# Kernel optimization log

Measured on AMD Instinct MI355X. Metric: run time of the kernel, lower is better.

## Reference

```python
import jax
import jax.numpy as jnp
from jax import lax

D_MODEL = 1024
BATCH = 4
SEQ = 4096
DEPTH = 4
DEC_BATCH = 128
DEC_SEQ = 4

MIX_WIDTH = D_MODEL
HEAD_DIM = 64
ATTN_WIDTH = D_MODEL // 2
N_HEADS = ATTN_WIDTH // HEAD_DIM
N_KV_HEADS = 2
GQA_GROUP = N_HEADS // N_KV_HEADS
KV_WIDTH = N_KV_HEADS * HEAD_DIM
WINDOW = 128
BLOCK_Q = 128
RWKV_WIDTH = D_MODEL // 4
RWKV_HEAD = 64
RWKV_HEADS = RWKV_WIDTH // RWKV_HEAD
LORA_W = 64
LORA_A = 64
LORA_G = 128
RWKV_PROJ = 3 * RWKV_WIDTH + LORA_W + LORA_A + LORA_G
LRU_WIDTH = D_MODEL // 4
LRU_BLOCKS = 4
LRU_BLOCK = LRU_WIDTH // LRU_BLOCKS
CONV_W = 4
LRU_C = 8.0
IN_COLS = ATTN_WIDTH + 2 * KV_WIDTH + RWKV_PROJ + 2 * LRU_WIDTH
IN_SPLITS = (ATTN_WIDTH, ATTN_WIDTH + KV_WIDTH, ATTN_WIDTH + 2 * KV_WIDTH,
             ATTN_WIDTH + 2 * KV_WIDTH + RWKV_PROJ, ATTN_WIDTH + 2 * KV_WIDTH + RWKV_PROJ + LRU_WIDTH)
RWKV_SPLITS = (RWKV_WIDTH, 2 * RWKV_WIDTH, 3 * RWKV_WIDTH, 3 * RWKV_WIDTH + LORA_W,
               3 * RWKV_WIDTH + LORA_W + LORA_A)
D_FF = -(-(8 * D_MODEL) // (3 * 256)) * 256
PLE_DIM = 256
RMS_EPS = 1e-6
GN_EPS = 64e-5


def rmsnorm(x, g):
    xf = x.astype(jnp.float32)
    y = xf * lax.rsqrt(jnp.mean(xf * xf, -1, keepdims=True) + RMS_EPS)
    return (y * g.astype(jnp.float32)).astype(x.dtype)


def _sink_probs(s, sink, mask):
    s = jnp.where(mask, s, -jnp.inf)
    m = jnp.maximum(jnp.max(s, -1, keepdims=True), sink)
    e = jnp.exp(s - m)
    return e / (jnp.sum(e, -1, keepdims=True) + jnp.exp(sink - m))


def swa_prompt(q, k, v, sinks):
    b, t = q.shape[:2]
    nb = t // BLOCK_Q
    qb = q.reshape(b, nb, BLOCK_Q, N_KV_HEADS, GQA_GROUP, HEAD_DIM)
    kb = k.reshape(b, nb, BLOCK_Q, N_KV_HEADS, HEAD_DIM)
    vb = v.reshape(b, nb, BLOCK_Q, N_KV_HEADS, HEAD_DIM)
    pad = ((0, 0), (1, 0), (0, 0), (0, 0), (0, 0))
    k_ext = jnp.concatenate([jnp.pad(kb[:, :-1], pad), kb], axis=2)
    v_ext = jnp.concatenate([jnp.pad(vb[:, :-1], pad), vb], axis=2)
    s = jnp.einsum('bnqhgd,bnkhd->bhgnqk', qb, k_ext,
                   preferred_element_type=jnp.float32) * (HEAD_DIM ** -0.5)
    qi = jnp.arange(BLOCK_Q)[:, None] + BLOCK_Q
    kj = jnp.arange(2 * BLOCK_Q)[None, :]
    d = qi - kj
    blk = jnp.arange(nb)[:, None, None]
    mask = (d >= 0) & (d <= WINDOW) & ((blk > 0) | (kj >= BLOCK_Q))
    sink = sinks.astype(jnp.float32).reshape(N_KV_HEADS, GQA_GROUP)[None, :, :, None, None, None]
    p = _sink_probs(s, sink, mask)
    o = jnp.einsum('bhgnqk,bnkhd->bnqhgd', p.astype(v.dtype), v_ext)
    return o.reshape(b, t, ATTN_WIDTH)


def swa_sample(q, k, v, ck, cv, sinks):
    b, tn = q.shape[:2]
    k_all = jnp.concatenate([ck.astype(k.dtype), k], axis=1)
    v_all = jnp.concatenate([cv.astype(v.dtype), v], axis=1)
    qg = q.reshape(b, tn, N_KV_HEADS, GQA_GROUP, HEAD_DIM)
    s = jnp.einsum('bqhgd,bkhd->bhgqk', qg, k_all,
                   preferred_element_type=jnp.float32) * (HEAD_DIM ** -0.5)
    d = (jnp.arange(tn)[:, None] + WINDOW) - jnp.arange(WINDOW + tn)[None, :]
    mask = (d >= 0) & (d <= WINDOW)
    sink = sinks.astype(jnp.float32).reshape(N_KV_HEADS, GQA_GROUP)[None, :, :, None, None]
    p = _sink_probs(s, sink, mask)
    o = jnp.einsum('bhgqk,bkhd->bqhgd', p.astype(v.dtype), v_all)
    return o.reshape(b, tn, ATTN_WIDTH), k_all[:, tn:], v_all[:, tn:]


def rwkv7_mix(proj, shift0, wkv0, lw):
    b, t = proj.shape[:2]
    f32 = jnp.float32
    prev = jnp.concatenate([shift0[:, None].astype(proj.dtype), proj[:, :-1]], axis=1)
    xs = proj + (prev - proj) * lw['rwkv_mu']
    r, k, v, xw, xa, xg = jnp.split(xs, RWKV_SPLITS, axis=-1)
    w_log = -jax.nn.softplus(-(lw['rwkv_w0'] + jnp.tanh(xw) @ lw['rwkv_w_up']).astype(f32)) - 0.5
    decay = jnp.exp(-jnp.exp(w_log))
    a = jax.nn.sigmoid((lw['rwkv_a0'] + xa @ lw['rwkv_a_up']).astype(f32))
    g = (jax.nn.sigmoid(xg) @ lw['rwkv_g_up']).astype(f32)

    def heads(z):
        return z.astype(f32).reshape(b, t, RWKV_HEADS, RWKV_HEAD)

    kk = heads(k * lw['rwkv_k_k'])
    kk = kk * lax.rsqrt(jnp.maximum(jnp.sum(kk * kk, -1, keepdims=True), 1e-24))
    k2 = k.astype(f32) * (1.0 + (a - 1.0) * lw['rwkv_k_a'].astype(f32))
    r_h, k_h, v_h, w_h, a_h = heads(r), heads(k2), heads(v), heads(decay), heads(a)

    def step(S, inp):
        r_t, w_t, k_t, v_t, kk_t, b_t = inp
        S = (S * w_t[:, :, None, :]
             - jnp.einsum('bhvk,bhk->bhv', S, kk_t)[..., None] * b_t[:, :, None, :]
             + v_t[..., None] * k_t[:, :, None, :])
        return S, jnp.einsum('bhvk,bhk->bhv', S, r_t)

    seq = tuple(jnp.moveaxis(z, 1, 0) for z in (r_h, w_h, k_h, v_h, kk, kk * a_h))
    wkv, y = lax.scan(step, wkv0.astype(f32), seq)
    y = jnp.moveaxis(y, 0, 1)
    mean = jnp.mean(y, -1, keepdims=True)
    var = jnp.mean(jnp.square(y - mean), -1, keepdims=True)
    y = (y - mean) * lax.rsqrt(var + GN_EPS)
    y = y.reshape(b, t, RWKV_WIDTH) * lw['rwkv_ln_w'] + lw['rwkv_ln_b']
    bonus = jnp.sum(r_h * k_h * lw['rwkv_r_k'].astype(f32), -1, keepdims=True) * v_h
    y = y + bonus.reshape(b, t, RWKV_WIDTH)
    return (y * g).astype(proj.dtype), proj[:, -1], wkv


def rglru_mix(xb, gb, conv0, h0, lw):
    b, t = xb.shape[:2]
    f32 = jnp.float32
    ext = jnp.concatenate([conv0.astype(xb.dtype), xb], axis=1)
    xc = lw['lru_conv_b'] + sum(ext[:, j:j + t] * lw['lru_conv_w'][j] for j in range(CONV_W))
    xh = xc.reshape(b, t, LRU_BLOCKS, LRU_BLOCK)
    r = jax.nn.sigmoid((jnp.einsum('bthi,hij->bthj', xh, lw['lru_w_a']).reshape(b, t, LRU_WIDTH)
                        + lw['lru_b_a']).astype(f32))
    i = jax.nn.sigmoid((jnp.einsum('bthi,hij->bthj', xh, lw['lru_w_i']).reshape(b, t, LRU_WIDTH)
                        + lw['lru_b_i']).astype(f32))
    log_a = LRU_C * r * jax.nn.log_sigmoid(lw['lru_L'].astype(f32))
    a = jnp.exp(log_a)
    u = jnp.sqrt(-jnp.expm1(2.0 * log_a)) * (i * xc.astype(f32))
    u = u.at[:, 0].add(a[:, 0] * h0.astype(f32))

    def combine(c1, c2):
        a1, b1 = c1
        a2, b2 = c2
        return a1 * a2, a2 * b1 + b2

    _, h = lax.associative_scan(combine, (a, u), axis=1)
    out = (h * jax.nn.gelu(gb.astype(f32))).astype(xb.dtype)
    return out, ext[:, -(CONV_W - 1):], h[:, -1]


def _layer(x, p, st, lw, sample):
    b, t = x.shape[:2]
    ck, cv, sh0, wkv0, conv0, h0 = st
    h = rmsnorm(x, lw['norm_mix_pre'])
    proj = h @ lw['w_in'] + lw['b_in']
    q, k, v, pb, xb, gb = jnp.split(proj, IN_SPLITS, axis=-1)
    q = q.reshape(b, t, N_HEADS, HEAD_DIM)
    k = k.reshape(b, t, N_KV_HEADS, HEAD_DIM)
    v = v.reshape(b, t, N_KV_HEADS, HEAD_DIM)
    if sample:
        o_a, nk, nv = swa_sample(q, k, v, ck, cv, lw['attn_sinks'])
    else:
        o_a = swa_prompt(q, k, v, lw['attn_sinks'])
        nk, nv = k[:, -WINDOW:], v[:, -WINDOW:]
    o_b, nsh, nwkv = rwkv7_mix(pb, sh0, wkv0, lw)
    o_c, nconv, nh = rglru_mix(xb, gb, conv0, h0, lw)
    mix = jnp.concatenate([o_a, o_b, o_c], axis=-1) @ lw['w_out'] + lw['b_out']
    x = x + rmsnorm(mix, lw['norm_mix_post'])
    f = rmsnorm(x, lw['norm_ffn_pre'])
    f = (jax.nn.silu(f @ lw['ffn_w_gate']) * (f @ lw['ffn_w_up'])) @ lw['ffn_w_down']
    x = x + rmsnorm(f, lw['norm_ffn_post'])
    x = x + jax.nn.sigmoid(x @ lw['ple_gate_w']) * (p @ lw['ple_w'])
    return x, (nk, nv, nsh, nwkv, nconv, nh)


def setup_inputs(seed: int = 0) -> dict:
    key = jax.random.key(seed)
    ks = jax.random.split(key, 64)
    cnt = iter(range(64))

    def nrm(shape, scale):
        return jax.random.normal(ks[next(cnt)], shape, jnp.float32) * scale

    def unif(shape, lo, hi):
        return jax.random.uniform(ks[next(cnt)], shape, jnp.float32, lo, hi)

    def gain(shape):
        return 1.0 + nrm(shape, 0.05)

    L = DEPTH
    inp = {}
    inp['x_prompt'] = nrm((BATCH, SEQ, D_MODEL), 1.0)
    inp['x_sample'] = nrm((DEC_BATCH, DEC_SEQ, D_MODEL), 1.0)
    inp['cache_k'] = nrm((L, DEC_BATCH, WINDOW, N_KV_HEADS, HEAD_DIM), 1.0)
    inp['cache_v'] = nrm((L, DEC_BATCH, WINDOW, N_KV_HEADS, HEAD_DIM), 1.0)
    inp['state_shift'] = nrm((L, DEC_BATCH, RWKV_PROJ), 1.0)
    inp['state_wkv'] = nrm((L, DEC_BATCH, RWKV_HEADS, RWKV_HEAD, RWKV_HEAD), 0.3)
    inp['state_conv'] = nrm((L, DEC_BATCH, CONV_W - 1, LRU_WIDTH), 1.0)
    inp['state_lru'] = nrm((L, DEC_BATCH, LRU_WIDTH), 0.5)
    inp['p_prompt'] = nrm((L, BATCH, SEQ, PLE_DIM), 1.0)
    inp['p_sample'] = nrm((L, DEC_BATCH, DEC_SEQ, PLE_DIM), 1.0)
    inp['norm_mix_pre'] = gain((L, D_MODEL))
    inp['norm_mix_post'] = gain((L, D_MODEL))
    inp['norm_ffn_pre'] = gain((L, D_MODEL))
    inp['norm_ffn_post'] = gain((L, D_MODEL))
    inp['w_in'] = nrm((L, D_MODEL, IN_COLS), D_MODEL ** -0.5)
    inp['b_in'] = nrm((L, IN_COLS), 0.02)
    inp['attn_sinks'] = nrm((L, N_HEADS), 1.0)
    inp['rwkv_mu'] = unif((L, RWKV_PROJ), 0.0, 1.0)
    inp['rwkv_w0'] = nrm((L, RWKV_WIDTH), 1.0)
    inp['rwkv_w_up'] = nrm((L, LORA_W, RWKV_WIDTH), 0.1)
    inp['rwkv_a0'] = nrm((L, RWKV_WIDTH), 0.5)
    inp['rwkv_a_up'] = nrm((L, LORA_A, RWKV_WIDTH), 0.1)
    inp['rwkv_g_up'] = nrm((L, LORA_G, RWKV_WIDTH), LORA_G ** -0.5)
    inp['rwkv_k_k'] = 0.85 + nrm((L, RWKV_WIDTH), 0.05)
    inp['rwkv_k_a'] = gain((L, RWKV_WIDTH))
    inp['rwkv_r_k'] = nrm((L, RWKV_HEADS, RWKV_HEAD), 0.1)
# ... rest of the reference not shown
```

## Files before the change

kernel.hip:

```cpp
#include <hip/hip_runtime.h>
#include <hip/hip_cooperative_groups.h>
#include <cstdio>
#include <cstdint>
#include <cstddef>
#include <cmath>
namespace cg = cooperative_groups;
namespace pg8 {
#define PG8_LAS __attribute__((address_space(3)))
typedef unsigned short bf16_t;
typedef short bf16x8 __attribute__((ext_vector_type(8)));
typedef float f32x4 __attribute__((ext_vector_type(4)));
typedef unsigned u32x4 __attribute__((ext_vector_type(4)));
constexpr int BM = 256, BK = 64, HALF = 128, HTB = HALF * BK * 2  , STAGE_BYTES = 8 * HTB, NXCD = 8, WGM = 8;

__host__ __device__ __forceinline__ int lds_byte(int r, int c) { const int st = (r >> 4) * 2 + (c >> 5), rr = r & 15, cc = c & 31, ob = rr * 64 + cc * 2; return st * 1024 + (ob ^ (((ob >> 9) & 1) << 5)); }
__host__ __device__ __forceinline__ void stage_rc(int b, int& R, int& C) { const int st = b / 1024, sb = b % 1024, swz = sb ^ (((sb >> 9) & 1) << 5); R = (st >> 1) * 16 + swz / 64; C = (st & 1) * 32 + (swz % 64) / 2; }
__host__ __device__ __forceinline__ int perm32(int rho) { const int n = rho >> 4, i = rho & 15; return 8 * (i >> 2) + 4 * n + (i & 3); }

struct Unit { int pm, pn; };
struct Gemm { const bf16_t* A; const bf16_t* Bt; int M, N, K; };

struct StaticOrder {
    int nM, nN, nwg, G, c;
    __host__ __device__ void init(int M, int N, int G_, int c_) { nM = M / BM; nN = N / BM; nwg = nM * nN; G = G_; c = c_; }
// ... 184 lines not shown
constexpr size_t O_WIN = 0, O_W2 = O_WIN + SZ_WIN, O_WOUT = O_W2 + SZ_W2, O_WGU = O_WOUT + SZ_WOUT, O_WD = O_WGU + SZ_WGU, O_WPG = O_WD + SZ_WD,
                 O_WP = O_WPG + SZ_WPG, WL = O_WP + SZ_WP;
constexpr size_t WS_W = 1u << 20, SZ_PBL = (size_t)M * PLE * 2, WS_PB = WS_W + NL * WL, SZ_ACT = (size_t)M * DM * 2, WS_HN = WS_PB + NL * SZ_PBL,
                 WS_R1 = WS_HN + SZ_ACT, SZ_R1 = (size_t)M * INC * 2, WS_R2 = WS_R1 + SZ_R1, SZ_F256 = (size_t)M * 256 * 4, WS_R3 = WS_R2 + 7 * SZ_F256,
                 WS_END = WS_R3 + 3 * SZ_F256;
static_assert(WL % 256 == 0 && SZ_R1 >= (size_t)M * DM * 4 && 7 * SZ_F256 >= (size_t)M * DFF * 2, "ws map");

constexpr size_t OUT_Y = 0, OUT_KP = (size_t)M * DM, OUT_VP = OUT_KP + (size_t)NL * NBP * 128 * 128, OUT_SHP = OUT_VP + (size_t)NL * NBP * 128 * 128,
                 OUT_WKVP = OUT_SHP + (size_t)NL * NBP * 1024, OUT_CVP = OUT_WKVP + (size_t)NL * NBP * 4 * 4096, OUT_LRP = OUT_CVP + (size_t)NL * NBP * 768,
                 OUT_KS = OUT_LRP + (size_t)NL * NBP * 256, OUT_VS = OUT_KS + (size_t)NL * DB * 128 * 128, OUT_SHS = OUT_VS + (size_t)NL * DB * 128 * 128,
                 OUT_WKVS = OUT_SHS + (size_t)NL * DB * 1024, OUT_CVS = OUT_WKVS + (size_t)NL * DB * 4 * 4096, OUT_LRS = OUT_CVS + (size_t)NL * DB * 768,
                 OUT_END = OUT_LRS + (size_t)NL * DB * 256;

enum { I_XP = 0, I_XS, I_CK, I_CV, I_SSH, I_SWKV, I_SCV, I_SLRU, I_PP, I_PS, I_NMPRE, I_NMPOST, I_NFPRE, I_NFPOST, I_WIN, I_BIN, I_SINK, I_MU, I_W0, I_WUP,
       I_A0, I_AUP, I_GUP, I_KK, I_KA, I_RK, I_LNW, I_LNB, I_CW, I_CB, I_WA, I_BA, I_WI, I_BI, I_L, I_WOUT, I_BOUT, I_WG, I_WU, I_WDN, I_PW, I_PGW, N_IN };

__device__ __forceinline__ unsigned f2bf(float f) { unsigned u = __float_as_uint(f); return (u + 0x7fffu + ((u >> 16) & 1u)) >> 16; }
__device__ __forceinline__ unsigned pk2(float lo, float hi) { return f2bf(lo) | (f2bf(hi) << 16); }
__device__ __forceinline__ float bflo(unsigned w) { return __uint_as_float(w << 16); }
__device__ __forceinline__ float bfhi(unsigned w) { return __uint_as_float(w & 0xffff0000u); }
__device__ __forceinline__ float bf1(bf16 b) { return __uint_as_float((unsigned)b << 16); }
__device__ __forceinline__ f32x4 ld_bf4(const bf16* p) { const u32x2 w = *(const u32x2*)p; return (f32x4){bflo(w.x), bfhi(w.x), bflo(w.y), bfhi(w.y)}; }
__device__ __forceinline__ void st_bf4(bf16* p, f32x4 v) { u32x2 w; w.x = pk2(v.x, v.y); w.y = pk2(v.z, v.w); *(u32x2*)p = w; }
__device__ __forceinline__ float sigm(float x) { return 1.f / (1.f + __expf(-x)); }
__device__ __forceinline__ float tanh_(float x) { return 1.f - 2.f / (__expf(2.f * x) + 1.f); }
__device__ __forceinline__ float gelu_t(float x) { return 0.5f * x * (1.f + tanh_(0.7978845608f * (x + 0.044715f * x * x * x))); }
__device__ __forceinline__ float wave_sum(float v) {
#pragma unroll
    for (int o = 1; o < 64; o <<= 1) v += __shfl_xor(v, o);
    return v;
}
template <int CTRL> __device__ __forceinline__ float dppf(float x) { return __builtin_bit_cast(float, __builtin_amdgcn_mov_dpp(__builtin_bit_cast(int, x), CTRL, 0xf, 0xf, true)); }
__device__ __forceinline__ float red16(float x) { x += dppf<0xB1>(x); x += dppf<0x4E>(x); x += dppf<0x141>(x); x += dppf<0x128>(x); return x; }
__device__ __forceinline__ void red16x2(float& p, float& q) {
    asm volatile("v_add_f32_dpp %0, %0, %0 quad_perm:[1,0,3,2] row_mask:0xf bank_mask:0xf bound_ctrl:1\n\t"
                 "v_add_f32_dpp %1, %1, %1 quad_perm:[1,0,3,2] row_mask:0xf bank_mask:0xf bound_ctrl:1\n\ts_nop 0\n\t"
                 "v_add_f32_dpp %0, %0, %0 quad_perm:[2,3,0,1] row_mask:0xf bank_mask:0xf bound_ctrl:1\n\t"
                 "v_add_f32_dpp %1, %1, %1 quad_perm:[2,3,0,1] row_mask:0xf bank_mask:0xf bound_ctrl:1\n\ts_nop 0\n\t"
                 "v_add_f32_dpp %0, %0, %0 row_half_mirror row_mask:0xf bank_mask:0xf bound_ctrl:1\n\t"
                 "v_add_f32_dpp %1, %1, %1 row_half_mirror row_mask:0xf bank_mask:0xf bound_ctrl:1\n\ts_nop 0\n\t"
                 "v_add_f32_dpp %0, %0, %0 row_ror:8 row_mask:0xf bank_mask:0xf bound_ctrl:1\n\t"
                 "v_add_f32_dpp %1, %1, %1 row_ror:8 row_mask:0xf bank_mask:0xf bound_ctrl:1\n\ts_nop 1"
                 : "+v"(p), "+v"(q));
}
__device__ __forceinline__ float dot4(f32x4 a, f32x4 b) { return (a.x * b.x + a.y * b.y) + (a.z * b.z + a.w * b.w); }

struct EpiF32 {
    static constexpr bool PERM = false, AFTER_DRAIN = false;
    float* O; int ldc; const float* bias;
    __device__ __forceinline__ void operator()(const f32x4 (&acc)[2][2][4][2], const Unit& u, int wr, int wc, int fr, int fq) const {
        asm volatile("" : "+v"(fr), "+v"(fq));
        const int row0 = u.pm * 256 + wr * 64 + fr, col0 = u.pn * 256 + wc * 32 + 4 * fq;
        f32x4 bv[2][2];
#pragma unroll
        for (int bj = 0; bj < 2; ++bj)
#pragma unroll
            for (int n = 0; n < 2; ++n) bv[bj][n] = bias ? *(const f32x4*)(bias + col0 + bj * 128 + n * 16) : (f32x4){0.f, 0.f, 0.f, 0.f};
#pragma unroll
        for (int ai = 0; ai < 2; ++ai)
#pragma unroll
            for (int m = 0; m < 4; ++m) { float* rowp = O + (size_t)(row0 + ai * 128 + m * 16) * ldc + col0;
#pragma unroll
                for (int bj = 0; bj < 2; ++bj)
#pragma unroll
                    for (int n = 0; n < 2; ++n) *(f32x4*)(rowp + bj * 128 + n * 16) = acc[ai][bj][m][n] + bv[bj][n]; }
    }
// ... 156 lines not shown

__device__ __forceinline__ void tr_item(const float* W, int ldw, bf16* WT, int ldt, int k0, int n0, int drow, int dcol, LAS float* scr, int lane) {
#pragma unroll 8
    for (int i = 0; i < 32; ++i) { const int kk = 2 * i + (lane >> 5); scr[kk * 33 + (lane & 31)] = W[(size_t)(k0 + kk) * ldw + n0 + (lane & 31)]; }
    LDS_WAIT(); asm volatile("" ::: "memory");
    const int c = lane & 7;
#pragma unroll
    for (int j = 0; j < 4; ++j) { const int n = (lane >> 3) + 8 * j; const LAS float* s = scr + (8 * c) * 33 + n;
        u32x4 o; o.x = pk2(s[0 * 33], s[1 * 33]); o.y = pk2(s[2 * 33], s[3 * 33]); o.z = pk2(s[4 * 33], s[5 * 33]); o.w = pk2(s[6 * 33], s[7 * 33]);
        *(u32x4*)(WT + (size_t)(drow + n) * ldt + dcol + 8 * c) = o; }
    LDS_WAIT(); asm volatile("" ::: "memory");
}
__device__ __forceinline__ void row_norm(const float* xrow, const float* g, bf16* orow, float* xcopy, int lane) {
    f32x4 v[4]; float ss = 0.f;
#pragma unroll
    for (int j = 0; j < 4; ++j) { v[j] = *(const f32x4*)(xrow + 4 * lane + 256 * j); ss += dot4(v[j], v[j]); }
    const float rs = rsqrtf(wave_sum(ss) * (1.f / DM) + 1e-6f);
#pragma unroll
    for (int j = 0; j < 4; ++j) { const f32x4 gg = *(const f32x4*)(g + 4 * lane + 256 * j); if (xcopy) *(f32x4*)(xcopy + 4 * lane + 256 * j) = v[j]; st_bf4(orow + 4 * lane + 256 * j, v[j] * rs * gg); }
}
__device__ __forceinline__ void row_update(const float* add, const float* gA, float* X, const float* gB, bf16* outB, int lane) {
    f32x4 a[4], x[4]; float ss = 0.f;
#pragma unroll
    for (int j = 0; j < 4; ++j) { a[j] = *(const f32x4*)(add + 4 * lane + 256 * j); x[j] = *(const f32x4*)(X + 4 * lane + 256 * j); ss += dot4(a[j], a[j]); }
    const float rs = rsqrtf(wave_sum(ss) * (1.f / DM) + 1e-6f); float s2 = 0.f;
#pragma unroll
    for (int j = 0; j < 4; ++j) { const f32x4 gg = *(const f32x4*)(gA + 4 * lane + 256 * j); x[j] = x[j] + a[j] * rs * gg; *(f32x4*)(X + 4 * lane + 256 * j) = x[j]; s2 += dot4(x[j], x[j]); }
    float r2 = 1.f;
    if (gB) r2 = rsqrtf(wave_sum(s2) * (1.f / DM) + 1e-6f);
#pragma unroll
    for (int j = 0; j < 4; ++j) { f32x4 o = x[j]; if (gB) o = o * r2 * *(const f32x4*)(gB + 4 * lane + 256 * j); st_bf4(outB + 4 * lane + 256 * j, o); }
}

__device__ __forceinline__ void p0_prologue(const Ctx& C, const Args& A) {
    LAS float* scr = (LAS float*)(C.lds + C.wave * 16384);
    constexpr int J0 = 16 * 72, J1 = 16 * 32, J2 = 16 * 88, J4 = 44 * 32, J5 = 16 * 32, J6 = 4 * 32, JL = J0 + J1 + 2 * J2 + J4 + J5 + J6;
    for (int it = C.gw; it < NL * JL; it += C.NGW) {
        const int l = it / JL; int r = it % JL; unsigned char* wl = C.ws + WS_W + (size_t)l * WL;
        const float* W; int ldw, ldt, kb, nb, drow; bf16* WT;
        if (r < J0) { W = INP(I_WIN) + (size_t)l * DM * INC; ldw = INC; WT = (bf16*)(wl + O_WIN); ldt = DM; kb = r / 72; nb = r % 72; drow = 32 * nb; }
        else if ((r -= J0) < J1) { W = INP(I_WOUT) + (size_t)l * DM * DM; ldw = DM; WT = (bf16*)(wl + O_WOUT); ldt = DM; kb = r / 32; nb = r % 32; drow = 32 * nb; }
        else if ((r -= J1) < J2) { W = INP(I_WG) + (size_t)l * DM * DFF; ldw = DFF; WT = (bf16*)(wl + O_WGU); ldt = DM; kb = r / 88; nb = r % 88; drow = (nb >> 2) * 256 + (nb & 3) * 32; }
        else if ((r -= J2) < J2) { W = INP(I_WU) + (size_t)l * DM * DFF; ldw = DFF; WT = (bf16*)(wl + O_WGU); ldt = DM; kb = r / 88; nb = r % 88; drow = (nb >> 2) * 256 + 128 + (nb & 3) * 32; }
        else if ((r -= J2) < J4) { W = INP(I_WDN) + (size_t)l * DFF * DM; ldw = DM; WT = (bf16*)(wl + O_WD); ldt = DFF; kb = r / 32; nb = r % 32; drow = 32 * nb; }
        else if ((r -= J4) < J5) { W = INP(I_PGW) + (size_t)l * DM * DM; ldw = DM; WT = (bf16*)(wl + O_WPG); ldt = DM; kb = r / 32; nb = r % 32; drow = 32 * nb; }
        else { r -= J5; W = INP(I_PW) + (size_t)l * PLE * DM; ldw = DM; WT = (bf16*)(wl + O_WP); ldt = PLE; kb = r / 32; nb = r % 32; drow = 32 * nb; }
        tr_item(W, ldw, WT, ldt, 64 * kb, 32 * nb, drow, 64 * kb, scr, C.lane);
    }
    const int gt = C.bid * 512 + C.tid, NT = C.G * 512;
    for (int e = gt; e < NL * N2 * K2; e += NT) {
        const int l = e / (N2 * K2), r = e % (N2 * K2), n = r / K2, k = r % K2; float v = 0.f;
        if (n < 256) { if (k < 64) v = INP(I_WUP)[((size_t)l * 64 + k) * 256 + n]; }
        else if (n < 512) { if (k >= 64 && k < 128) v = INP(I_AUP)[((size_t)l * 64 + (k - 64)) * 256 + (n - 256)]; }
        else if (n < 768) { if (k >= 128 && k < 256) v = INP(I_GUP)[((size_t)l * 128 + (k - 128)) * 256 + (n - 512)]; }
        else { const int tt = (n - 768) >> 8, rr = (n - 768) & 255, cc = 128 * tt + (rr & 127), h = cc >> 6, j = cc & 63;
            if (k >= 256 && ((k - 256) >> 6) == h) v = ((rr >> 7) ? INP(I_WI) : INP(I_WA))[(((size_t)l * 4 + h) * 64 + ((k - 256) & 63)) * 64 + j]; }
        ((bf16*)(C.ws + WS_W + (size_t)l * WL + O_W2))[r] = (bf16)f2bf(v);
    }
    for (int e = gt; e < NL * M * (PLE / 4); e += NT) {
        const int l = e / (M * 64), r = e % (M * 64), m = r >> 6, c4 = (r & 63) * 4;
        const float* src = m < MP ? INP(I_PP) + ((size_t)l * MP + m) * PLE + c4 : INP(I_PS) + ((size_t)l * MS + (m - MP)) * PLE + c4;
        st_bf4((bf16*)(C.ws + WS_PB + (size_t)l * SZ_PBL) + (size_t)m * PLE + c4, *(const f32x4*)src);
    }
    for (int m = C.gw; m < M; m += C.NGW) {
        const float* src = m < MP ? INP(I_XP) + (size_t)m * DM : INP(I_XS) + (size_t)(m - MP) * DM;
        row_norm(src, INP(I_NMPRE), (bf16*)(C.ws + WS_HN) + (size_t)m * DM, C.out + (size_t)m * DM, C.lane);
    }
}

__device__ __forceinline__ void e1_prep(const Ctx& C, const Args& A, int l) {
    const bf16* PROJ = (const bf16*)(C.ws + WS_R1);
    float* R = (float*)(C.ws + WS_R2); float* Ks = R + (size_t)M * 256; float* V = Ks + (size_t)M * 256; float* KK = V + (size_t)M * 256;
    bf16* A2 = (bf16*)(C.ws + WS_R3);
    const int lane = C.lane, c4 = 4 * lane;
    for (int m = C.gw; m < M; m += C.NGW) {
        const bool samp = m >= MP; int b, t;
        if (!samp) { b = m >> 12; t = m & 4095; } else { b = (m - MP) >> 2; t = (m - MP) & 3; }
        const bf16* pr = PROJ + (size_t)m * INC;
#pragma unroll
        for (int cg = 0; cg < 4; ++cg) {
            const int col = 256 * cg + c4;
            const f32x4 cur = ld_bf4(pr + C_RW + col); f32x4 prv = (f32x4){0.f, 0.f, 0.f, 0.f};
            if (t > 0) prv = ld_bf4(pr - INC + C_RW + col);
            else if (samp) prv = *(const f32x4*)(INP(I_SSH) + ((size_t)l * DB + b) * 1024 + col);
            const f32x4 mu = *(const f32x4*)(INP(I_MU) + l * 1024 + col);
            const f32x4 xs = cur + (prv - cur) * mu;
            if (cg == 0) *(f32x4*)(R + (size_t)m * 256 + c4) = xs;
            else if (cg == 1) { *(f32x4*)(Ks + (size_t)m * 256 + c4) = xs; f32x4 kk = xs * *(const f32x4*)(INP(I_KK) + l * 256 + c4);
                const float ss = red16(dot4(kk, kk)); kk = kk * rsqrtf(fmaxf(ss, 1e-24f)); *(f32x4*)(KK + (size_t)m * 256 + c4) = kk; }
            else if (cg == 2) *(f32x4*)(V + (size_t)m * 256 + c4) = xs;
            else { f32x4 o;
                if (lane < 16) o = (f32x4){tanh_(xs.x), tanh_(xs.y), tanh_(xs.z), tanh_(xs.w)};
                else if (lane < 32) o = xs;
                else o = (f32x4){sigm(xs.x), sigm(xs.y), sigm(xs.z), sigm(xs.w)};
                st_bf4(A2 + (size_t)m * K2 + c4, o); }
        }
// ... 23 lines not shown
    s = s * w + (k2 * v - bv * sa);
    y = red16(dot4(s, r));
}
__device__ __forceinline__ void rwkv_prompt(const Ctx& C, const RwkvPtrs& P, int wg, float* wkv_out  ) {
    constexpr int TC = 32, VEC = TC * 64 * 4, O_V = 5 * VEC, O_CC = O_V + TC * 16 * 4, BUF = O_CC + TC * 8, O_Y = 2 * BUF, O_DUMP = O_Y + 2 * TC * 64;
    const int chain = wg >> 2, b = chain >> 2, h = chain & 3, qr = wg & 3, tid = C.tid, lane = C.lane, wave = C.wave;
    const size_t m0 = (size_t)b * T;
    const int lstep = tid >> 4, lq = tid & 15;
    const int vstep = tid >> 2, vq = tid & 3;
    f32x4 st[5], stv; float c1 = 0.f, c2 = 0.f;
    f32x4 s = (f32x4){0.f, 0.f, 0.f, 0.f};
    const int row = 16 * qr + 4 * wave + (lane >> 4), cq = lane & 15;
#define RW_LOAD(c) do { const size_t o_ = (m0 + (size_t)(c) * TC + lstep) * 256 + h * 64 + 4 * lq; \
        st[0] = *(const f32x4*)(P.W + o_); st[1] = *(const f32x4*)(P.KK + o_); st[2] = *(const f32x4*)(P.BV + o_); st[3] = *(const f32x4*)(P.K + o_); st[4] = *(const f32x4*)(P.R + o_); \
        if (tid < 128) stv = *(const f32x4*)(P.V + (m0 + (size_t)(c) * TC + vstep) * 256 + h * 64 + 16 * qr + 4 * vq); } while (0)
#define RW_STORE(bufi) do { LAS unsigned char* bb = C.lds + (bufi) * BUF; c1 = red16(dot4(st[3], st[4])); c2 = red16(dot4(st[2], st[4])); st[4] = st[4] * st[0]; \
        _Pragma("unroll") for (int i = 0; i < 5; ++i) *(LAS f32x4*)(bb + i * VEC + (lstep * 64 + 4 * lq) * 4) = st[i]; \
        if (lq == 0) { *(LAS float*)(bb + O_CC + lstep * 8) = c1; *(LAS float*)(bb + O_CC + lstep * 8 + 4) = c2; } \
        if (tid < 128) *(LAS f32x4*)(bb + O_V + (vstep * 16 + 4 * vq) * 4) = stv; } while (0)
    RW_LOAD(0); RW_STORE(0); __syncthreads();
    for (int c = 0; c < T / TC; ++c) {
        if (c > 0) P.YR[(m0 + (size_t)(c - 1) * TC + lstep) * 256 + h * 64 + 16 * qr + lq] = *(const LAS float*)(C.lds + O_Y + ((c - 1) & 1) * (TC * 64) + (lstep * 16 + lq) * 4);
        if (c + 1 < T / TC) RW_LOAD(c + 1);
        if (wave < 4) {
            const LAS unsigned char* bb = C.lds + (c & 1) * BUF; LAS float* yb = (LAS float*)(C.lds + O_Y + (c & 1) * (TC * 64));
            const int vo = O_V + (4 * wave + (lane >> 4)) * 4, lo = 16 * cq;
            LAS unsigned char* ya = (cq == 0) ? (LAS unsigned char*)(yb + 4 * wave + (lane >> 4)) : (C.lds + O_DUMP + C.tid * 4);
            f32x4 w = *(const LAS f32x4*)(bb + 0 * VEC + lo), kk = *(const LAS f32x4*)(bb + 1 * VEC + lo), bv = *(const LAS f32x4*)(bb + 2 * VEC + lo),
                  k2 = *(const LAS f32x4*)(bb + 3 * VEC + lo), wr = *(const LAS f32x4*)(bb + 4 * VEC + lo);
            float v = *(const LAS float*)(bb + vo), a1 = *(const LAS float*)(bb + O_CC), a2 = *(const LAS float*)(bb + O_CC + 4);
            float yprev = 0.f;
#pragma unroll 8
            for (int i = 0; i < TC; ++i) {
                if (i > 0) *(LAS float*)(ya + (i - 1) * 64) = yprev;
                const int in = (i + 1 < TC) ? i + 1 : i;
                const f32x4 nw = *(const LAS f32x4*)(bb + 0 * VEC + in * 256 + lo), nkk = *(const LAS f32x4*)(bb + 1 * VEC + in * 256 + lo), nbv = *(const LAS f32x4*)(bb + 2 * VEC + in * 256 + lo),
                            nk2 = *(const LAS f32x4*)(bb + 3 * VEC + in * 256 + lo), nwr = *(const LAS f32x4*)(bb + 4 * VEC + in * 256 + lo);
                const float nv = *(const LAS float*)(bb + vo + in * 64), na1 = *(const LAS float*)(bb + O_CC + in * 8), na2 = *(const LAS float*)(bb + O_CC + in * 8 + 4);
                f32x2 pa = s.xy * kk.xy, pq = s.xy * wr.xy; pa = s.zw * kk.zw + pa; pq = s.zw * wr.zw + pq;
                float sa = pa.x + pa.y, qs = pq.x + pq.y; asm volatile("s_nop 1" ::: ); red16x2(sa, qs);
                const float y = qs + v * a1 - sa * a2;
                s = s * w + (k2 * v - bv * sa);
                yprev = y;
                w = nw; kk = nkk; bv = nbv; k2 = nk2; wr = nwr; v = nv; a1 = na1; a2 = na2;
            }
            *(LAS float*)(ya + (TC - 1) * 64) = yprev;
        }
        if (c + 1 < T / TC) RW_STORE((c + 1) & 1);
        __syncthreads();
    }
    P.YR[(m0 + (size_t)(T / TC - 1) * TC + lstep) * 256 + h * 64 + 16 * qr + lq] = *(const LAS float*)(C.lds + O_Y + ((T / TC - 1) & 1) * (TC * 64) + (lstep * 16 + lq) * 4);
#undef RW_LOAD
#undef RW_STORE
    if (wave < 4) *(f32x4*)(wkv_out + (((size_t)b * 4 + h) * 64 + row) * 64 + 4 * cq) = s;
    __syncthreads();
}
__device__ __forceinline__ void rwkv_sample_item(const RwkvPtrs& P, int item, const float* wkv_in, float* wkv_out, int lane) {
    const int rg = item & 15, h = (item >> 4) & 3, b = item >> 6, row = 4 * rg + (lane >> 4), cq = lane & 15;
    const size_t so = (((size_t)b * 4 + h) * 64 + row) * 64 + 4 * cq;
    f32x4 s = *(const f32x4*)(wkv_in + so);
#pragma unroll
    for (int i = 0; i < DS; ++i) { const size_t m = (size_t)MP + 4 * b + i, o = m * 256 + h * 64 + 4 * cq;
        float y; rwkv_step(s, *(const f32x4*)(P.W + o), *(const f32x4*)(P.KK + o), *(const f32x4*)(P.BV + o), *(const f32x4*)(P.K + o), *(const f32x4*)(P.R + o), P.V[m * 256 + h * 64 + row], y);
        if (cq == 0) P.YR[m * 256 + h * 64 + row] = y; }
    *(f32x4*)(wkv_out + so) = s;
}
__device__ __forceinline__ void lru_prompt_item(const Ctx& C, int item, const float* AL, const float* U, const bf16* PROJ, bf16* MIXCAT, float* lru_out  ) {
    const int b = item >> 4, c = (item & 15) * 16 + (C.tid & 15), seg = C.tid >> 4; constexpr int SL = T / 32;
    const size_t m0 = (size_t)b * T + (size_t)seg * SL;
    LAS float* sA = (LAS float*)C.lds; LAS float* sH = sA + 512;
    float Ap = 1.f, H = 0.f;
#pragma unroll 8
    for (int i = 0; i < SL; ++i) { const float a = AL[(m0 + i) * 256 + c], u = U[(m0 + i) * 256 + c]; H = a * H + u; Ap *= a; }
    sA[C.tid] = Ap; sH[C.tid] = H;
    __syncthreads();
// ... 100 lines not shown
        for (int o = 1; o < 32; o <<= 1) sum += __shfl_xor(sum, o);
        const float inv = 1.f / (sum + __expf(sink - mx));
#pragma unroll
        for (int k5 = 0; k5 < 5; ++k5) { const int key = kl + 32 * k5; if (key < 136) Pf[qr * 136 + key] = sc[k5] * inv; } }
    __syncthreads();
    { const int qr = tid >> 5, d = (tid & 31) * 2, i = qr >> 2, g = qr & 3; float o0 = 0.f, o1 = 0.f;
#pragma unroll 4
        for (int key = 0; key < 132; ++key) { const float p = Pf[qr * 136 + key]; o0 += p * Vf[key * 64 + d]; o1 += p * Vf[key * 64 + d + 1]; }
        *(unsigned*)(MIXCAT + ((size_t)MP + 4 * b + i) * DM + (kvh * 4 + g) * 64 + d) = pk2(o0, o1); }
    __syncthreads();
}

__device__ __forceinline__ void s_phase(const Ctx& C, const Args& A, int l) {
    const bf16* PROJ = (const bf16*)(C.ws + WS_R1); bf16* MIXCAT = (bf16*)(C.ws + WS_HN);
    float* R = (float*)(C.ws + WS_R2); const size_t S = (size_t)M * 256;
    RwkvPtrs P{R, R + S, R + 2 * S, R + 3 * S, R + 4 * S, R + 5 * S, (float*)(C.ws + WS_R3)};
    const float* AL = (const float*)(C.ws + WS_R3) + S; const float* U = AL + S;
    float* out = C.out;
    constexpr int NSCAN = 64;
    if (C.bid < NSCAN) { rwkv_prompt(C, P, C.bid, out + OUT_WKVP + (size_t)l * NBP * 4 * 4096); return; }
    constexpr int N0 = 256, N1 = N0 + 64, N2_ = N1 + 256, N3 = N2_ + 1024, N4 = N3 + 64;
    for (int it = C.bid - NSCAN; it < N4; it += C.G - NSCAN) {
        if (it < N0) swa_prompt_item(C, it, PROJ, MIXCAT, INP(I_SINK) + l * 8);
        else if (it < N1) lru_prompt_item(C, it - N0, AL, U, PROJ, MIXCAT, out + OUT_LRP + (size_t)l * NBP * 256);
        else if (it < N2_) swa_sample_item(C, it - N1, PROJ, MIXCAT, INP(I_SINK) + l * 8, INP(I_CK) + (size_t)l * DB * 16384, INP(I_CV) + (size_t)l * DB * 16384,
                                          out + OUT_KS + (size_t)l * DB * 16384, out + OUT_VS + (size_t)l * DB * 16384);
        else if (it < N3) rwkv_sample_item(P, (it - N2_) * 8 + C.wave, INP(I_SWKV) + (size_t)l * DB * 4 * 4096, out + OUT_WKVS + (size_t)l * DB * 4 * 4096, C.lane);
        else { const int e = (it - N3) * 512 + C.tid, b = e >> 8, c = e & 255; float h = INP(I_SLRU)[((size_t)l * DB + b) * 256 + c];
#pragma unroll
            for (int i = 0; i < DS; ++i) { const size_t m = (size_t)MP + 4 * b + i; h = AL[m * 256 + c] * h + U[m * 256 + c];
                MIXCAT[m * DM + 768 + c] = (bf16)f2bf(h * gelu_t(bf1(PROJ[m * INC + C_GB + c]))); }
            out[OUT_LRS + ((size_t)l * DB + b) * 256 + c] = h; }
    }
}

__device__ __forceinline__ void e3_post(const Ctx& C, const Args& A, int l) {
    const float* R = (const float*)(C.ws + WS_R2); const size_t S = (size_t)M * 256;
    const float *K = R + S, *V = R + 2 * S, *G = R + 6 * S, *YR = (const float*)(C.ws + WS_R3);
    bf16* MIXCAT = (bf16*)(C.ws + WS_HN); const int c4 = 4 * C.lane;
    const f32x4 lw = *(const f32x4*)(INP(I_LNW) + l * 256 + c4), lb = *(const f32x4*)(INP(I_LNB) + l * 256 + c4), rk = *(const f32x4*)(INP(I_RK) + l * 256 + c4);
    for (int m = C.gw; m < M; m += C.NGW) {
        const size_t o = (size_t)m * 256 + c4;
        const f32x4 y = *(const f32x4*)(YR + o), r = *(const f32x4*)(R + o), k = *(const f32x4*)(K + o), v = *(const f32x4*)(V + o), g = *(const f32x4*)(G + o);
        const float mean = red16((y.x + y.y) + (y.z + y.w)) * (1.f / 64.f); const f32x4 d = y - mean;
        const float var = red16(dot4(d, d)) * (1.f / 64.f); const float rs = rsqrtf(var + 64e-5f);
        const float bonus = red16(dot4(r * k, rk));
        st_bf4(MIXCAT + (size_t)m * DM + 512 + c4, (d * rs * lw + lb + v * bonus) * g);
    }
}
constexpr int LDS_BYTES = 131072 + 64;
#ifndef MK_MULTI
#define MK_MULTI 0
#endif
#ifndef MK_DUP
#define MK_DUP 0
#endif
enum { PH_P0 = 0, PH_G1, PH_E1, PH_G2, PH_S, PH_E3, PH_G3, PH_E4, PH_G4, PH_G5, PH_E5, PH_G6, PH_E0, PH_N };

__device__ __forceinline__ Ctx make_ctx(int wave0, LAS unsigned char* lds) {
    Ctx D; int z_ = 0; asm volatile("" : "+v"(z_)); int ln_ = __builtin_amdgcn_mbcnt_hi(-1, __builtin_amdgcn_mbcnt_lo(-1, z_));
    D.lane = ln_; D.wave = wave0; D.tid = wave0 * 64 + ln_;
    int b_ = blockIdx.x; asm volatile("" : "+s"(b_)); D.bid = b_; D.gw = b_ * 8 + wave0; D.G = gridDim.x; D.NGW = D.G * 8;
    D.lds = lds; D.out = (float*)inp_ld(N_IN); D.ws = (unsigned char*)inp_ld(N_IN + 1);
    return D;
}
template <int PH> __device__ __forceinline__ void run_phase(const Args& A, int wave0, LAS unsigned char* lds, int l_in) {
// ... 29 lines not shown
        pg8::Gemm g{(const bf16*)(ws + WS_R2), (const bf16*)(wl + O_WD), M, DM, DFF}; pg8::StaticOrder So; So.init(M, DM, C.G, C.bid);
        EpiF32 E{MIX, DM, nullptr};
        pg8::gemm_phase<EpiF32, pg8::StaticOrder, true, true>(C.lds, g, So, E, C.tid); }
    if constexpr (PH == PH_E5)
        for (int m = C.gw; m < M; m += C.NGW) row_update(MIX + (size_t)m * DM, INP(I_NFPOST) + l * DM, X + (size_t)m * DM, nullptr, HN + (size_t)m * DM, C.lane);
    if constexpr (PH == PH_G6) {
        pg8::StaticOrder So; So.init(M, DM, C.G, C.bid);
        { pg8::Gemm g{(const bf16*)(ws + WS_PB + (size_t)l * SZ_PBL), (const bf16*)(wl + O_WP), M, DM, PLE}; EpiF32 E{R2, DM, nullptr};
          pg8::gemm_phase<EpiF32, pg8::StaticOrder, true, true>(C.lds, g, So, E, C.tid); }
        { pg8::Gemm g{HN, (const bf16*)(wl + O_WPG), M, DM, DM}; EpiPle E{X, R2};
          pg8::gemm_phase<EpiPle, pg8::StaticOrder, true, true>(C.lds, g, So, E, C.tid); } }
    if constexpr (PH == PH_E0)
        for (int m = C.gw; m < M; m += C.NGW) row_norm(X + (size_t)m * DM, INP(I_NMPRE) + (l + 1) * DM, HN + (size_t)m * DM, nullptr, C.lane);
}

#if MK_MULTI
template <int PH> __global__ void __launch_bounds__(512, 2) mk_one(Args A, int l) {
    extern __shared__ __attribute__((aligned(16))) unsigned char lds_raw[];
    const int wave0 = __builtin_amdgcn_readfirstlane((int)threadIdx.x >> 6);
    run_phase<PH>(A, wave0, (LAS unsigned char*)lds_raw, l);
}
#else
__global__ void __launch_bounds__(512, 2) mk_fwd(Args A) {
    extern __shared__ __attribute__((aligned(16))) unsigned char lds_raw[];
    cg::grid_group grid = cg::this_grid();
    const int wave0 = __builtin_amdgcn_readfirstlane((int)threadIdx.x >> 6);
    LAS unsigned char* lds = (LAS unsigned char*)lds_raw;
    if (threadIdx.x < 16) ((LAS unsigned*)lds)[131072 / 4 + threadIdx.x] = 0u;
    __syncthreads();
    const unsigned xbar_x = __builtin_amdgcn_readfirstlane(xcd_barrier_post((unsigned*)inp_ld(N_IN + 1), (volatile LAS unsigned*)(lds + 131072), (int)threadIdx.x).x);
#define GRID_BAR() do { int z_ = 0; asm volatile("" : "+v"(z_)); int ln_ = __builtin_amdgcn_mbcnt_hi(-1, __builtin_amdgcn_mbcnt_lo(-1, z_)); XcdBarrier xb_; xb_.bar = (unsigned*)inp_ld(N_IN + 1); xb_.x = xbar_x; \
        xb_.st = (volatile LAS unsigned*)(lds + 131072); xcd_barrier(xb_, wave0 * 64 + ln_); } while (0)
    run_phase<PH_P0>(A, wave0, lds, 0);
    grid.sync();
#pragma unroll 1
    for (int l = 0; l < NL; ++l) {
#define RP(PH) do { run_phase<PH>(A, wave0, lds, l); GRID_BAR(); if (MK_DUP & (1 << PH)) { run_phase<PH>(A, wave0, lds, l); GRID_BAR(); } } while (0)
        RP(PH_G1); RP(PH_E1); RP(PH_G2); RP(PH_S); RP(PH_E3); RP(PH_G3); RP(PH_E4); RP(PH_G4); RP(PH_G5); RP(PH_E5);
        run_phase<PH_G6>(A, wave0, lds, l);
        if (l + 1 < NL) { GRID_BAR(); RP(PH_E0); }
    }
}
#endif
}

#if MK_MULTI
template <int PH> static void launch_one(const mk::Args& a, int l, int grid, hipStream_t stream) {
    static bool attr = false;
    if (!attr) { (void)hipFuncSetAttribute((const void*)mk::mk_one<PH>, hipFuncAttributeMaxDynamicSharedMemorySize, mk::LDS_BYTES); attr = true; }
    hipLaunchKernelGGL(mk::mk_one<PH>, dim3(grid), dim3(512), mk::LDS_BYTES, stream, a, l);
}
#endif
extern "C" void kernel_launch(void* const* d_in, const int* in_sizes, int n_in, void* d_out, int out_size, void* d_ws, size_t ws_size, hipStream_t stream) {
    using namespace mk;
    static int grid = 0;
    if (grid == 0) {
        if (n_in != N_IN || (size_t)out_size != OUT_END || ws_size < WS_END) {
            fprintf(stderr, "kernel_launch: shape mismatch: n_in %d (want %d), out %d (want %zu), ws %zu (want >= %zu); nothing launched\n", n_in, (int)N_IN, out_size, (size_t)OUT_END, ws_size, (size_t)WS_END);
            grid = -1; return; }
        int dev = 0, cus = 0;
        (void)hipGetDevice(&dev); (void)hipDeviceGetAttribute(&cus, hipDeviceAttributeMultiprocessorCount, dev);
#if !MK_MULTI
        int per_cu = 0;
        if (hipFuncSetAttribute((const void*)mk_fwd, hipFuncAttributeMaxDynamicSharedMemorySize, LDS_BYTES) != hipSuccess) { fprintf(stderr, "kernel_launch: hipFuncSetAttribute failed\n"); grid = -1; return; }
        if (hipOccupancyMaxActiveBlocksPerMultiprocessor(&per_cu, (const void*)mk_fwd, 512, LDS_BYTES) != hipSuccess || per_cu < 1) fprintf(stderr, "kernel_launch: note: occupancy query gave %d\n", per_cu);
        (void)hipGetLastError();
#endif
        grid = cus;
        if (grid < 128) { fprintf(stderr, "kernel_launch: %d CUs: too few for this kernel\n", grid); grid = -1; return; }
    }
// ... 20 lines not shown
```

Baseline: 5.580 ms.

## Overlap per-layer weight conversion with scan phase and hand-schedule RWKV recurrence

The up-front conversion of all layers' weights to bf16 is split per layer. Layer 0 is converted in the prologue, and the conversion for layer l+1 runs on the non-scan workgroups during the scan phase of layer l, hiding it behind the latency-bound recurrence. The RWKV inner loop is rewritten in inline assembly with sched barriers so the DPP reductions interleave with independent multiplies. Debug knobs add extra barriers or duplicated phases under MK_DUP bits. The main risks are load imbalance if conversion outlasts the scan, and fragile, compiler-opaque asm scheduling.

Measured after the change: 5.363 ms. -3.9%, faster.

```diff
diff --git a/kernel.hip b/kernel.hip
--- a/kernel.hip
+++ b/kernel.hip
@@ -240,6 +240,9 @@
 }
 template <int CTRL> __device__ __forceinline__ float dppf(float x) { return __builtin_bit_cast(float, __builtin_amdgcn_mov_dpp(__builtin_bit_cast(int, x), CTRL, 0xf, 0xf, true)); }
 __device__ __forceinline__ float red16(float x) { x += dppf<0xB1>(x); x += dppf<0x4E>(x); x += dppf<0x141>(x); x += dppf<0x128>(x); return x; }
+__device__ __forceinline__ float vmul(float a, float b) { float d; asm("v_mul_f32 %0, %1, %2" : "=v"(d) : "v"(a), "v"(b)); return d; }
+__device__ __forceinline__ float vfma(float a, float b, float c) { float d; asm("v_fma_f32 %0, %1, %2, %3" : "=v"(d) : "v"(a), "v"(b), "v"(c)); return d; }
+__device__ __forceinline__ float vfnma(float a, float b, float c) { float d; asm("v_fma_f32 %0, -%1, %2, %3" : "=v"(d) : "v"(a), "v"(b), "v"(c)); return d; }
 __device__ __forceinline__ void red16x2(float& p, float& q) {
     asm volatile("v_add_f32_dpp %0, %0, %0 quad_perm:[1,0,3,2] row_mask:0xf bank_mask:0xf bound_ctrl:1\n\t"
                  "v_add_f32_dpp %1, %1, %1 quad_perm:[1,0,3,2] row_mask:0xf bank_mask:0xf bound_ctrl:1\n\ts_nop 0\n\t"
@@ -462,11 +465,12 @@
     for (int j = 0; j < 4; ++j) { f32x4 o = x[j]; if (gB) o = o * r2 * *(const f32x4*)(gB + 4 * lane + 256 * j); st_bf4(outB + 4 * lane + 256 * j, o); }
 }
 
-__device__ __forceinline__ void p0_prologue(const Ctx& C, const Args& A) {
+__device__ __forceinline__ void convert_layer(const Ctx& C, const Args& A, int l, int gw0, int ngw, int gt, int NT) {
     LAS float* scr = (LAS float*)(C.lds + C.wave * 16384);
     constexpr int J0 = 16 * 72, J1 = 16 * 32, J2 = 16 * 88, J4 = 44 * 32, J5 = 16 * 32, J6 = 4 * 32, JL = J0 + J1 + 2 * J2 + J4 + J5 + J6;
-    for (int it = C.gw; it < NL * JL; it += C.NGW) {
-        const int l = it / JL; int r = it % JL; unsigned char* wl = C.ws + WS_W + (size_t)l * WL;
+    unsigned char* wl = C.ws + WS_W + (size_t)l * WL;
+    for (int it = gw0; it < JL; it += ngw) {
+        int r = it;
         const float* W; int ldw, ldt, kb, nb, drow; bf16* WT;
         if (r < J0) { W = INP(I_WIN) + (size_t)l * DM * INC; ldw = INC; WT = (bf16*)(wl + O_WIN); ldt = DM; kb = r / 72; nb = r % 72; drow = 32 * nb; }
         else if ((r -= J0) < J1) { W = INP(I_WOUT) + (size_t)l * DM * DM; ldw = DM; WT = (bf16*)(wl + O_WOUT); ldt = DM; kb = r / 32; nb = r % 32; drow = 32 * nb; }
@@ -477,21 +481,23 @@
         else { r -= J5; W = INP(I_PW) + (size_t)l * PLE * DM; ldw = DM; WT = (bf16*)(wl + O_WP); ldt = PLE; kb = r / 32; nb = r % 32; drow = 32 * nb; }
         tr_item(W, ldw, WT, ldt, 64 * kb, 32 * nb, drow, 64 * kb, scr, C.lane);
     }
-    const int gt = C.bid * 512 + C.tid, NT = C.G * 512;
-    for (int e = gt; e < NL * N2 * K2; e += NT) {
-        const int l = e / (N2 * K2), r = e % (N2 * K2), n = r / K2, k = r % K2; float v = 0.f;
+    for (int r = gt; r < N2 * K2; r += NT) {
+        const int n = r / K2, k = r % K2; float v = 0.f;
         if (n < 256) { if (k < 64) v = INP(I_WUP)[((size_t)l * 64 + k) * 256 + n]; }
         else if (n < 512) { if (k >= 64 && k < 128) v = INP(I_AUP)[((size_t)l * 64 + (k - 64)) * 256 + (n - 256)]; }
         else if (n < 768) { if (k >= 128 && k < 256) v = INP(I_GUP)[((size_t)l * 128 + (k - 128)) * 256 + (n - 512)]; }
         else { const int tt = (n - 768) >> 8, rr = (n - 768) & 255, cc = 128 * tt + (rr & 127), h = cc >> 6, j = cc & 63;
             if (k >= 256 && ((k - 256) >> 6) == h) v = ((rr >> 7) ? INP(I_WI) : INP(I_WA))[(((size_t)l * 4 + h) * 64 + ((k - 256) & 63)) * 64 + j]; }
-        ((bf16*)(C.ws + WS_W + (size_t)l * WL + O_W2))[r] = (bf16)f2bf(v);
-    }
-    for (int e = gt; e < NL * M * (PLE / 4); e += NT) {
-        const int l = e / (M * 64), r = e % (M * 64), m = r >> 6, c4 = (r & 63) * 4;
+        ((bf16*)(wl + O_W2))[r] = (bf16)f2bf(v);
+    }
+    for (int r = gt; r < M * (PLE / 4); r += NT) {
+        const int m = r >> 6, c4 = (r & 63) * 4;
         const float* src = m < MP ? INP(I_PP) + ((size_t)l * MP + m) * PLE + c4 : INP(I_PS) + ((size_t)l * MS + (m - MP)) * PLE + c4;
         st_bf4((bf16*)(C.ws + WS_PB + (size_t)l * SZ_PBL) + (size_t)m * PLE + c4, *(const f32x4*)src);
     }
+}
+__device__ __forceinline__ void p0_prologue(const Ctx& C, const Args& A) {
+    convert_layer(C, A, 0, C.gw, C.NGW, C.bid * 512 + C.tid, C.G * 512);
     for (int m = C.gw; m < M; m += C.NGW) {
         const float* src = m < MP ? INP(I_XP) + (size_t)m * DM : INP(I_XS) + (size_t)(m - MP) * DM;
         row_norm(src, INP(I_NMPRE), (bf16*)(C.ws + WS_HN) + (size_t)m * DM, C.out + (size_t)m * DM, C.lane);
@@ -581,15 +587,35 @@
             float yprev = 0.f;
 #pragma unroll 8
             for (int i = 0; i < TC; ++i) {
+                float sa, qs, t0, t1, t2, t3, y;
+                asm volatile("v_mul_f32 %0, %2, %6\n\tv_mul_f32 %1, %2, %10\n\tv_fma_f32 %0, %3, %7, %0\n\tv_fma_f32 %1, %3, %11, %1\n\t"
+                             "v_fma_f32 %0, %4, %8, %0\n\tv_fma_f32 %1, %4, %12, %1\n\tv_fma_f32 %0, %5, %9, %0\n\tv_fma_f32 %1, %5, %13, %1"
+                             : "=&v"(sa), "=&v"(qs)
+                             : "v"(s.x), "v"(s.y), "v"(s.z), "v"(s.w), "v"(kk.x), "v"(kk.y), "v"(kk.z), "v"(kk.w), "v"(wr.x), "v"(wr.y), "v"(wr.z), "v"(wr.w));
+                __builtin_amdgcn_sched_barrier(0);
                 if (i > 0) *(LAS float*)(ya + (i - 1) * 64) = yprev;
                 const int in = (i + 1 < TC) ? i + 1 : i;
                 const f32x4 nw = *(const LAS f32x4*)(bb + 0 * VEC + in * 256 + lo), nkk = *(const LAS f32x4*)(bb + 1 * VEC + in * 256 + lo), nbv = *(const LAS f32x4*)(bb + 2 * VEC + in * 256 + lo),
                             nk2 = *(const LAS f32x4*)(bb + 3 * VEC + in * 256 + lo), nwr = *(const LAS f32x4*)(bb + 4 * VEC + in * 256 + lo);
                 const float nv = *(const LAS float*)(bb + vo + in * 64), na1 = *(const LAS float*)(bb + O_CC + in * 8), na2 = *(const LAS float*)(bb + O_CC + in * 8 + 4);
-                f32x2 pa = s.xy * kk.xy, pq = s.xy * wr.xy; pa = s.zw * kk.zw + pa; pq = s.zw * wr.zw + pq;
-                float sa = pa.x + pa.y, qs = pq.x + pq.y; asm volatile("s_nop 1" ::: ); red16x2(sa, qs);
-                const float y = qs + v * a1 - sa * a2;
-                s = s * w + (k2 * v - bv * sa);
+                __builtin_amdgcn_sched_barrier(0);
+                asm volatile("v_mul_f32 %2, %6, %10\n\tv_mul_f32 %3, %7, %10\n\t"
+                             "v_add_f32_dpp %0, %0, %0 quad_perm:[1,0,3,2] row_mask:0xf bank_mask:0xf bound_ctrl:1\n\tv_add_f32_dpp %1, %1, %1 quad_perm:[1,0,3,2] row_mask:0xf bank_mask:0xf bound_ctrl:1\n\t"
+                             "v_mul_f32 %4, %8, %10\n\t"
+                             "v_add_f32_dpp %0, %0, %0 quad_perm:[2,3,0,1] row_mask:0xf bank_mask:0xf bound_ctrl:1\n\tv_add_f32_dpp %1, %1, %1 quad_perm:[2,3,0,1] row_mask:0xf bank_mask:0xf bound_ctrl:1\n\t"
+                             "v_mul_f32 %5, %9, %10\n\t"
+                             "v_add_f32_dpp %0, %0, %0 row_half_mirror row_mask:0xf bank_mask:0xf bound_ctrl:1\n\tv_add_f32_dpp %1, %1, %1 row_half_mirror row_mask:0xf bank_mask:0xf bound_ctrl:1\n\t"
+                             "s_nop 0\n\t"
+                             "v_add_f32_dpp %0, %0, %0 row_ror:8 row_mask:0xf bank_mask:0xf bound_ctrl:1\n\tv_add_f32_dpp %1, %1, %1 row_ror:8 row_mask:0xf bank_mask:0xf bound_ctrl:1"
+                             : "+v"(sa), "+v"(qs), "=&v"(t0), "=&v"(t1), "=&v"(t2), "=&v"(t3)
+                             : "v"(k2.x), "v"(k2.y), "v"(k2.z), "v"(k2.w), "v"(v));
+                asm volatile("v_fma_f32 %5, -%9, %14, %5\n\tv_fma_f32 %6, -%9, %15, %6\n\tv_fma_f32 %7, -%9, %16, %7\n\tv_fma_f32 %8, -%9, %17, %8\n\t"
+                             "v_fma_f32 %0, %11, %12, %10\n\t"
+                             "v_fma_f32 %1, %1, %18, %5\n\tv_fma_f32 %2, %2, %19, %6\n\tv_fma_f32 %3, %3, %20, %7\n\tv_fma_f32 %4, %4, %21, %8\n\t"
+                             "v_fma_f32 %0, -%9, %13, %0"
+                             : "=&v"(y), "+v"(s.x), "+v"(s.y), "+v"(s.z), "+v"(s.w), "+v"(t0), "+v"(t1), "+v"(t2), "+v"(t3)
+                             : "v"(sa), "v"(qs), "v"(v), "v"(a1), "v"(a2), "v"(bv.x), "v"(bv.y), "v"(bv.z), "v"(bv.w), "v"(w.x), "v"(w.y), "v"(w.z), "v"(w.w));
+                __builtin_amdgcn_sched_barrier(0);
                 yprev = y;
                 w = nw; kk = nkk; bv = nbv; k2 = nk2; wr = nwr; v = nv; a1 = na1; a2 = na2;
             }
@@ -756,6 +782,7 @@
                 MIXCAT[m * DM + 768 + c] = (bf16)f2bf(h * gelu_t(bf1(PROJ[m * INC + C_GB + c]))); }
             out[OUT_LRS + ((size_t)l * DB + b) * 256 + c] = h; }
     }
+    if (l + 1 < NL) convert_layer(C, A, l + 1, (C.bid - NSCAN) * 8 + C.wave, (C.G - NSCAN) * 8, (C.bid - NSCAN) * 512 + C.tid, (C.G - NSCAN) * 512);
 }
 
 __device__ __forceinline__ void e3_post(const Ctx& C, const Args& A, int l) {
@@ -851,10 +878,11 @@
 #define GRID_BAR() do { int z_ = 0; asm volatile("" : "+v"(z_)); int ln_ = __builtin_amdgcn_mbcnt_hi(-1, __builtin_amdgcn_mbcnt_lo(-1, z_)); XcdBarrier xb_; xb_.bar = (unsigned*)inp_ld(N_IN + 1); xb_.x = xbar_x; \
         xb_.st = (volatile LAS unsigned*)(lds + 131072); xcd_barrier(xb_, wave0 * 64 + ln_); } while (0)
     run_phase<PH_P0>(A, wave0, lds, 0);
+    if (MK_DUP & 1) { GRID_BAR(); run_phase<PH_P0>(A, wave0, lds, 0); }
     grid.sync();
 #pragma unroll 1
     for (int l = 0; l < NL; ++l) {
-#define RP(PH) do { run_phase<PH>(A, wave0, lds, l); GRID_BAR(); if (MK_DUP & (1 << PH)) { run_phase<PH>(A, wave0, lds, l); GRID_BAR(); } } while (0)
+#define RP(PH) do { run_phase<PH>(A, wave0, lds, l); GRID_BAR(); if (MK_DUP & (1 << 20)) GRID_BAR(); if (MK_DUP & (1 << PH)) { run_phase<PH>(A, wave0, lds, l); GRID_BAR(); } } while (0)
         RP(PH_G1); RP(PH_E1); RP(PH_G2); RP(PH_S); RP(PH_E3); RP(PH_G3); RP(PH_E4); RP(PH_G4); RP(PH_G5); RP(PH_E5);
         run_phase<PH_G6>(A, wave0, lds, l);
         if (l + 1 < NL) { GRID_BAR(); RP(PH_E0); }
```
